# Performance work log

Hardware: AMD Instinct MI355X
Metric: run time of the kernel (lower is better)

The kernel has to match this reference:

```python
import jax
import jax.numpy as jnp
from jax import lax


D_MODEL = 4096
BATCH = 2
SEQ = 8192
DEPTH = 2

HEAD_DIM = 128
MIX_WIDTH = D_MODEL
A_HEADS = MIX_WIDTH // (2 * HEAD_DIM)
B_HEADS = MIX_WIDTH // (2 * HEAD_DIM)
A_WIDTH = A_HEADS * HEAD_DIM
B_WIDTH = B_HEADS * HEAD_DIM
HGRN_CHUNK = 64
SB_Q_BLOCK = 128
NSA_HEADS = MIX_WIDTH // HEAD_DIM
NSA_KV_HEADS = 4
NSA_GROUP = NSA_HEADS // NSA_KV_HEADS
KV_WIDTH = NSA_KV_HEADS * HEAD_DIM
CMP_LEN = 32
CMP_STRIDE = 16
SLC_LEN = 64
SLC_TOP = 16
WINDOW = 512
NSA_Q_BLOCK = 64
N_MEM = 256
XA_HEADS = 4
XA_WIDTH = XA_HEADS * HEAD_DIM
D_FF = ((8 * D_MODEL // 3 + 255) // 256) * 256
CONV_W = 3
ROPE_THETA = 10000.0
DN_ALPHA = (2 * DEPTH) ** 0.25
DN_BETA = (8 * DEPTH) ** -0.25
N_EVEN = (DEPTH + 1) // 2
N_ODD = DEPTH // 2
LN_EPS = 1e-5
RMS_EPS = 1e-6
NEG_INF = -1e30
FORCE_SCORE = 1e9


def layer_norm(x, g, b):
    xf = x.astype(jnp.float32)
    mu = jnp.mean(xf, axis=-1, keepdims=True)
    var = jnp.mean(jnp.square(xf - mu), axis=-1, keepdims=True)
    y = (xf - mu) * lax.rsqrt(var + LN_EPS) * g.astype(jnp.float32) + b.astype(jnp.float32)
    return y.astype(x.dtype)


def rope(t, pos):
    half = t.shape[-1] // 2
    inv_freq = ROPE_THETA ** (-jnp.arange(half, dtype=jnp.float32) / half)
    ang = pos.astype(jnp.float32)[:, None] * inv_freq[None, :]
    cos = jnp.cos(ang)[None, :, None, :]
    sin = jnp.sin(ang)[None, :, None, :]
    tf = t.astype(jnp.float32)
    t1, t2 = tf[..., :half], tf[..., half:]
    return jnp.concatenate([t1 * cos - t2 * sin, t2 * cos + t1 * sin], axis=-1).astype(t.dtype)


def masked_softmax(s, mask):
    s = jnp.where(mask, s, NEG_INF)
    return jnp.where(mask, jax.nn.softmax(s, axis=-1), 0.0)


def hgrn2_chunked(q, f_logit, i, lb):
    B, S, H, Dk = q.shape
    Dv = i.shape[-1]
    C = HGRN_CHUNK
    NC = S // C
    zf = f_logit.astype(jnp.float32)
    log_f = jnp.log(lb + (1.0 - lb) * jax.nn.sigmoid(zf))
    k = (1.0 - lb) * jax.nn.sigmoid(-zf)

    def chunks(t):
        return t.reshape(B, NC, C, H, t.shape[-1]).transpose(1, 0, 3, 2, 4)

    qc = chunks(q.astype(jnp.float32))
    kc = chunks(k)
    vc = chunks(i.astype(jnp.float32))
    bc = jnp.cumsum(chunks(log_f), axis=3)
    causal = jnp.tril(jnp.ones((C, C), dtype=bool))[:, :, None]

    def step(state, inp):
        q_, k_, v_, b_ = inp
        diff = b_[:, :, :, None, :] - b_[:, :, None, :, :]
        decay = jnp.exp(jnp.where(causal, diff, -jnp.inf))
        scores = jnp.einsum('bhtd,bhtsd->bhts', q_, decay * k_[:, :, None, :, :])
        o = jnp.einsum('bhts,bhsv->bhtv', scores, v_)
        o = o + jnp.einsum('bhtd,bhdv->bhtv', q_ * jnp.exp(b_), state)
        b_last = b_[:, :, -1, :]
        k_dec = k_ * jnp.exp(b_last[:, :, None, :] - b_)
        state = state * jnp.exp(b_last)[..., None] + jnp.einsum('bhsd,bhsv->bhdv', k_dec, v_)
        return state, o

    state0 = jnp.zeros((B, H, Dk, Dv), jnp.float32)
    _, o = lax.scan(step, state0, (qc, kc, vc, bc))
    return o.transpose(1, 0, 3, 2, 4).reshape(B, S, H, Dv)


def stick_breaking_attention(q, k, v):
    B, S, H, Dh = q.shape
    nb = S // SB_Q_BLOCK
    scale = Dh ** -0.5
    key_pos = jnp.arange(S)
    qb = q.reshape(B, nb, SB_Q_BLOCK, H, Dh).transpose(1, 0, 3, 2, 4)

    def block(args):
        q_blk, bi = args
        z = jnp.einsum('bhqd,bshd->bhqs', q_blk, k, preferred_element_type=jnp.float32) * scale
        t = bi * SB_Q_BLOCK + jnp.arange(SB_Q_BLOCK)
        mask = key_pos[None, :] < t[:, None]
        log_1m = jnp.where(mask, jax.nn.log_sigmoid(-z), 0.0)
        rev = lax.cumsum(log_1m, axis=3, reverse=True) - log_1m
        w = jnp.where(mask, jnp.exp(jax.nn.log_sigmoid(z) + rev), 0.0)
        return jnp.einsum('bhqs,bshd->bqhd', w.astype(v.dtype), v)

    out = lax.map(block, (qb, jnp.arange(nb)))
    return out.transpose(1, 0, 2, 3, 4).reshape(B, S, H, Dh)


def hgrn_stickbreak_mixer(h, w_in, lb, norm_w, w_out):
    B, S, _ = h.shape
    proj = h @ w_in
    cuts = [A_WIDTH, 2 * A_WIDTH, 3 * A_WIDTH, 4 * A_WIDTH, 4 * A_WIDTH + B_WIDTH, 4 * A_WIDTH + 2 * B_WIDTH]
    a_q, a_f, a_i, a_g, b_q, b_k, b_v = jnp.split(proj, cuts, axis=-1)

    def heads(t, n):
        return t.reshape(B, S, n, HEAD_DIM)

    o_a = hgrn2_chunked(heads(a_q, A_HEADS), heads(a_f, A_HEADS), heads(a_i, A_HEADS),
                        lb.reshape(A_HEADS, HEAD_DIM))
    gate = jax.nn.silu(heads(a_g, A_HEADS).astype(jnp.float32))
    o_a = o_a * lax.rsqrt(jnp.mean(jnp.square(o_a), axis=-1, keepdims=True) + RMS_EPS) \
        * norm_w.astype(jnp.float32) * gate
    o_b = stick_breaking_attention(heads(b_q, B_HEADS), heads(b_k, B_HEADS), heads(b_v, B_HEADS))
    o = jnp.concatenate([o_a.astype(h.dtype).reshape(B, S, A_WIDTH), o_b.reshape(B, S, B_WIDTH)], axis=-1)
    return o @ w_out


def compress_blocks(t, pos_emb, w1, w2, n_cmp):
    idx = jnp.arange(n_cmp)[:, None] * CMP_STRIDE + jnp.arange(CMP_LEN)[None, :]
    blocks = t[:, idx] + pos_emb[None, None, :, None, :]
    hid = jax.nn.gelu(jnp.einsum('bnlgd,lde->bnge', blocks, w1), approximate=False)
    return jnp.einsum('bnge,ef->bngf', hid, w2)


def nsa_mixer(h, w_in, cmp_pos, cmp_w1, cmp_w2, w_out, pos):
    B, S, _ = h.shape
    G, R, Dh = NSA_KV_HEADS, NSA_GROUP, HEAD_DIM
    scale = Dh ** -0.5
    proj = h @ w_in
    q_w = NSA_HEADS * Dh
    cuts = [q_w + j * KV_WIDTH for j in range(7)]
    q, kc, vc, ks, vs, kw, vw, gl = jnp.split(proj, cuts, axis=-1)
    q = q.reshape(B, S, NSA_HEADS, Dh)
    q_nope = q.reshape(B, S, G, R, Dh)
    q_rot = rope(q, pos).reshape(B, S, G, R, Dh)
    kc, vc, ks, vs, kw, vw = [t.reshape(B, S, G, Dh) for t in (kc, vc, ks, vs, kw, vw)]
    ks = rope(ks, pos)
    kw = rope(kw, pos)
    gates = jax.nn.sigmoid(gl.astype(jnp.float32)).reshape(B, S, G, R, 3)

    n_cmp = (S - CMP_LEN) // CMP_STRIDE + 1
    k_cmp = compress_blocks(kc, cmp_pos[0], cmp_w1[0], cmp_w2[0], n_cmp)
    v_cmp = compress_blocks(vc, cmp_pos[1], cmp_w1[1], cmp_w2[1], n_cmp)
    cmp_start = jnp.arange(n_cmp) * CMP_STRIDE
    cmp_end = cmp_start + CMP_LEN - 1
    n_slc = S // SLC_LEN
    n_top = min(SLC_TOP, n_slc)
    slc_start = jnp.arange(n_slc) * SLC_LEN
    overlap = ((cmp_start[:, None] < slc_start[None, :] + SLC_LEN)
               & (cmp_start[:, None] + CMP_LEN > slc_start[None, :])).astype(jnp.float32)
    k_blocks = ks.reshape(B, n_slc, SLC_LEN, G, Dh).transpose(0, 3, 1, 2, 4)
    v_blocks = vs.reshape(B, n_slc, SLC_LEN, G, Dh).transpose(0, 3, 1, 2, 4)
    b_ix = jnp.arange(B)[:, None, None, None]
    g_ix = jnp.arange(G)[None, :, None, None]
    kw_pad = jnp.pad(kw, ((0, 0), (WINDOW, 0), (0, 0), (0, 0)))
    vw_pad = jnp.pad(vw, ((0, 0), (WINDOW, 0), (0, 0), (0, 0)))
    QB = NSA_Q_BLOCK
    nb = S // QB

    def block(bi):
        q0 = bi * QB
        t = q0 + jnp.arange(QB)
        qr = lax.dynamic_slice_in_dim(q_rot, q0, QB, axis=1)
        qn = lax.dynamic_slice_in_dim(q_nope, q0, QB, axis=1)
        gt = lax.dynamic_slice_in_dim(gates, q0, QB, axis=1)
        s_c = jnp.einsum('bqgrd,bngd->bgrqn', qn, k_cmp, preferred_element_type=jnp.float32) * scale
        p_c = masked_softmax(s_c, cmp_end[None, :] <= t[:, None])
        o_c = jnp.einsum('bgrqn,bngd->bqgrd', p_c.astype(v_cmp.dtype), v_cmp)
        imp = jnp.einsum('bgrqn,nj->bgqj', p_c, overlap)
        cur = t // SLC_LEN
        j = jnp.arange(n_slc)
        forced = (j[None, :] == 0) | (j[None, :] == cur[:, None]) | (j[None, :] == cur[:, None] - 1)
        allowed = j[None, :] * SLC_LEN <= t[:, None]
        score = jnp.where(forced, FORCE_SCORE, jnp.where(allowed, imp, -1.0))
        _, idx = lax.top_k(score, n_top)
        k_sel = k_blocks[b_ix, g_ix, idx]
        v_sel = v_blocks[b_ix, g_ix, idx]
        tok = idx[..., None] * SLC_LEN + jnp.arange(SLC_LEN)
        smask = (tok <= t[None, None, :, None, None]).reshape(B, G, 1, QB, n_top * SLC_LEN)
        s_s = jnp.einsum('bqgrd,bgqkld->bgrqkl', qr, k_sel, preferred_element_type=jnp.float32) * scale
        p_s = masked_softmax(s_s.reshape(B, G, R, QB, n_top * SLC_LEN), smask)
        o_s = jnp.einsum('bgrqkl,bgqkld->bqgrd',
                         p_s.reshape(B, G, R, QB, n_top, SLC_LEN).astype(v_sel.dtype), v_sel)
        kwb = lax.dynamic_slice_in_dim(kw_pad, q0, QB + WINDOW, axis=1)
        vwb = lax.dynamic_slice_in_dim(vw_pad, q0, QB + WINDOW, axis=1)
        kp = q0 - WINDOW + jnp.arange(QB + WINDOW)
        wmask = (kp[None, :] >= 0) & (kp[None, :] <= t[:, None]) & (kp[None, :] > t[:, None] - WINDOW)
        s_w = jnp.einsum('bqgrd,bkgd->bgrqk', qr, kwb, preferred_element_type=jnp.float32) * scale
        p_w = masked_softmax(s_w, wmask)
        o_w = jnp.einsum('bgrqk,bkgd->bqgrd', p_w.astype(vwb.dtype), vwb)
        out = gt[..., 0:1] * o_c + gt[..., 1:2] * o_s + gt[..., 2:3] * o_w
        return out.astype(h.dtype)

    o = lax.map(block, jnp.arange(nb))
    o = o.transpose(1, 0, 2, 3, 4, 5).reshape(B, S, NSA_HEADS * Dh)
    return o @ w_out


def memory_cross_attention(h, mem, w_q, w_kv, w_o):
    B, S, _ = h.shape
    q = (h @ w_q).reshape(B, S, XA_HEADS, HEAD_DIM)
    kv = (mem @ w_kv).reshape(mem.shape[0], mem.shape[1], 2, XA_HEADS, HEAD_DIM)
    k, v = kv[:, :, 0], kv[:, :, 1]
    s = jnp.einsum('bshd,bmhd->bhsm', q, k, preferred_element_type=jnp.float32) * HEAD_DIM ** -0.5
    p = jax.nn.softmax(s, axis=-1)
    o = jnp.einsum('bhsm,bmhd->bshd', p.astype(v.dtype), v).reshape(B, S, XA_WIDTH)
    return o @ w_o


def conv_glu_ffn(h, w_up, conv_w, w_down):
    S = h.shape[1]
    a, u = jnp.split(h @ w_up, 2, axis=-1)
    a_pad = jnp.pad(a, ((0, 0), (CONV_W - 1, 0), (0, 0)))
    c = conv_w[CONV_W - 1] * a
    for tap in range(CONV_W - 1):
        c = c + conv_w[tap] * a_pad[:, tap:tap + S]
    return (jax.nn.gelu(c, approximate=False) * u) @ w_down


# ... rest of the reference not shown
```

## Files before the change

kernel.hip:

```cpp
#include <hip/hip_runtime.h>
#include <cstdio>
#include <cstdint>
namespace pg8 {
#define PG8_LAS __attribute__((address_space(3)))
typedef unsigned short bf16_t;
typedef short bf16x8 __attribute__((ext_vector_type(8)));
typedef float f32x4 __attribute__((ext_vector_type(4)));
typedef unsigned u32x4 __attribute__((ext_vector_type(4)));
constexpr int BM = 256, BK = 64, HALF = 128, HTB = HALF * BK * 2  , STAGE_BYTES = 8 * HTB, NXCD = 8, WGM = 8;

__host__ __device__ __forceinline__ int lds_byte(int r, int c) { const int st = (r >> 4) * 2 + (c >> 5), rr = r & 15, cc = c & 31, ob = rr * 64 + cc * 2; return st * 1024 + (ob ^ (((ob >> 9) & 1) << 5)); }
__host__ __device__ __forceinline__ void stage_rc(int b, int& R, int& C) { const int st = b / 1024, sb = b % 1024, swz = sb ^ (((sb >> 9) & 1) << 5); R = (st >> 1) * 16 + swz / 64; C = (st & 1) * 32 + (swz % 64) / 2; }
__host__ __device__ __forceinline__ int perm32(int rho) { const int n = rho >> 4, i = rho & 15; return 8 * (i >> 2) + 4 * n + (i & 3); }

struct Unit { int pm, pn; };
struct Gemm { const bf16_t* A; const bf16_t* Bt; int M, N, K; };

struct StaticOrder {
    int nM, nN, nwg, G, c;
    __host__ __device__ void init(int M, int N, int G_, int c_) { nM = M / BM; nN = N / BM; nwg = nM * nN; G = G_; c = c_; }
    __host__ __device__ bool next(int i, Unit& u) const {
        const long L = (long)i * G + c; if (L >= nwg) return false;
        int wgid = (int)L; { const int q = nwg / NXCD, r = nwg % NXCD, xcd = wgid % NXCD, off = wgid / NXCD; wgid = (xcd < r ? xcd * (q + 1) : r * (q + 1) + (xcd - r) * q) + off; }
        const int nig = WGM * nN, gid = wgid / nig, fm = gid * WGM, gsz = (nM - fm) < WGM ? (nM - fm) : WGM;
// ... 610 lines not shown
__device__ __forceinline__ void attn_finish(f32x16& p0, f32x16& p1, f32x16* o, float& m_reg, float& l_reg, LAS float* wsc, int vb, int r32, int hi) {
  float alpha; softmax_tile(p0, p1, m_reg, l_reg, alpha);
  rescale_o(o, alpha, wsc, r32, hi);
  bf16x8 pa0, pa1, pa2, pa3; pack_p(p0, p1, pa0, pa1, pa2, pa3);
  pv_d0(o, vb, pa0, pa1, pa2, pa3);
}
__device__ __forceinline__ void load_q(bf16x8* qr, const bf16* Qw) {
#pragma unroll
  for (int d0 = 0; d0 < 8; ++d0) qr[d0] = *(const bf16x8*)(Qw + d0 * 16);
}

struct Frame {
    LAS unsigned char* lds;
    unsigned char* ws;
    int tid, lane, wave, G, bid;
    __device__ __forceinline__ void fresh() { int t = threadIdx.x; asm volatile("" : "+v"(t)); tid = t; lane = t & 63; wave = __builtin_amdgcn_readfirstlane(t >> 6);
        int g_ = gridDim.x, b_ = blockIdx.x; asm volatile("" : "+s"(g_), "+s"(b_)); G = g_; bid = b_; }
};
struct Args { const float* in[19]; float* out; unsigned char* ws; int ph_lo, ph_hi; };
enum { IN_X = 0, IN_MEM, IN_AB_W_IN, IN_HGRN_LB, IN_HGRN_NW, IN_AB_W_OUT, IN_NSA_W_IN, IN_NSA_CMP_POS, IN_NSA_CMP_W1, IN_NSA_CMP_W2, IN_NSA_W_OUT,
       IN_XA_WQ, IN_XA_WKV, IN_XA_WO, IN_FFN_UP, IN_FFN_CONV, IN_FFN_DOWN, IN_LN_G, IN_LN_B };

__device__ __forceinline__ void p0_transpose_item(const float* W, int K, int N, bf16* WT, LAS float* scr, int item, int lane) {
    const int nblk = N / 32, kb = item / nblk, nb = item % nblk, k0 = 64 * kb, n0 = 32 * nb;
#pragma unroll 8
    for (int i = 0; i < 32; ++i) { const int kk = 2 * i + (lane >> 5); scr[kk * 33 + (lane & 31)] = W[(size_t)(k0 + kk) * N + n0 + (lane & 31)]; }
    LDS_WAIT(); asm volatile("" ::: "memory");
    const int c = lane & 7;
#pragma unroll
    for (int j = 0; j < 4; ++j) { const int n = (lane >> 3) + 8 * j; const LAS float* s = scr + (8 * c) * 33 + n;
        v4u o; o.x = pk2(s[0 * 33], s[1 * 33]); o.y = pk2(s[2 * 33], s[3 * 33]); o.z = pk2(s[4 * 33], s[5 * 33]); o.w = pk2(s[6 * 33], s[7 * 33]);
        *(GAS v4u*)(WT + (size_t)(n0 + n) * K + k0 + 8 * c) = o; }
    LDS_WAIT(); asm volatile("" ::: "memory");
}
__device__ __forceinline__ void p0_transpose_item_fold(const float* W, int K, int N, bf16* WT, LAS float* scr, int item, int lane, const float* g, const float* b, long long* cs, long long* b2) {
    const int nblk = N / 32, kb = item / nblk, nb = item % nblk, k0 = 64 * kb, n0 = 32 * nb;
#pragma unroll 8
    for (int i = 0; i < 32; ++i) { const int kk = 2 * i + (lane >> 5); scr[kk * 33 + (lane & 31)] = W[(size_t)(k0 + kk) * N + n0 + (lane & 31)]; }
    LDS_WAIT(); asm volatile("" ::: "memory");
    const int c = lane & 7;
    const f32x4 g0 = *(const f32x4*)(g + k0 + 8 * c), g1 = *(const f32x4*)(g + k0 + 8 * c + 4), b0 = *(const f32x4*)(b + k0 + 8 * c), b1 = *(const f32x4*)(b + k0 + 8 * c + 4);
    const float gg[8] = {g0.x, g0.y, g0.z, g0.w, g1.x, g1.y, g1.z, g1.w}, bb[8] = {b0.x, b0.y, b0.z, b0.w, b1.x, b1.y, b1.z, b1.w};
#pragma unroll
    for (int j = 0; j < 4; ++j) { const int n = (lane >> 3) + 8 * j; const LAS float* s = scr + (8 * c) * 33 + n;
        float sc = 0.f, sb = 0.f; unsigned w[4];
#pragma unroll
        for (int q = 0; q < 4; ++q) { const float x0 = s[(2 * q) * 33], x1 = s[(2 * q + 1) * 33]; const unsigned r0 = f2bf(x0 * gg[2 * q]), r1 = f2bf(x1 * gg[2 * q + 1]);
            w[q] = r0 | (r1 << 16); sc += bf2f((unsigned short)r0) + bf2f((unsigned short)r1); sb += x0 * bb[2 * q] + x1 * bb[2 * q + 1]; }
        *(GAS v4u*)(WT + (size_t)(n0 + n) * K + k0 + 8 * c) = (v4u){w[0], w[1], w[2], w[3]};
        sc += __shfl_xor(sc, 1); sc += __shfl_xor(sc, 2); sc += __shfl_xor(sc, 4); sb += __shfl_xor(sb, 1); sb += __shfl_xor(sb, 2); sb += __shfl_xor(sb, 4);
        if (c == 0) { atomicAdd((unsigned long long*)(cs + n0 + n), (unsigned long long)(long long)rintf(sc * pg8::FOLD_SCALE)); atomicAdd((unsigned long long*)(b2 + n0 + n), (unsigned long long)(long long)rintf(sb * pg8::FOLD_SCALE)); } }
    LDS_WAIT(); asm volatile("" ::: "memory");
}
__device__ __forceinline__ void transpose_mat_fold(Frame& F, const float* W, int K, int N, bf16* WT, const float* g, const float* b, long long* cs, long long* b2) {
    LAS float* scr = (LAS float*)(F.lds + RING_OFF + F.wave * 16384);
    const int gw = F.bid * NWAVES + F.wave, NGW = F.G * NWAVES;
    const int nitems = (K / 64) * (N / 32);
    for (int it = gw; it < nitems; it += NGW) p0_transpose_item_fold(W, K, N, WT, scr, it, F.lane, g, b, cs, b2);
}
__device__ __forceinline__ void transpose_mat(Frame& F, const float* W, int K, int N, bf16* WT) {
    LAS float* scr = (LAS float*)(F.lds + RING_OFF + F.wave * 16384);
    const int gw = F.bid * NWAVES + F.wave, NGW = F.G * NWAVES;
    const int nitems = (K / 64) * (N / 32);
    for (int it = gw; it < nitems; it += NGW) p0_transpose_item(W, K, N, WT, scr, it, F.lane);
}
__device__ __forceinline__ void cvt_flat(Frame& F, const float* src, bf16* dst, long n8) {
    for (long i = (long)F.bid * NTHR + F.tid; i < n8; i += (long)F.G * NTHR) {
        const f32x4 a = *(const f32x4*)(src + i * 8), b = *(const f32x4*)(src + i * 8 + 4);
        v4u o; o.x = pk2(a.x, a.y); o.y = pk2(a.z, a.w); o.z = pk2(b.x, b.y); o.w = pk2(b.z, b.w);
        *(v4u*)(dst + i * 8) = o; }
}
__device__ __forceinline__ void p0_prologue(Frame& F, const Args& A) {
    unsigned char* ws = F.ws;
    transpose_mat(F, A.in[IN_AB_W_IN], DM, AB_IN, (bf16*)(ws + WS_W_ABIN));
    transpose_mat(F, A.in[IN_AB_W_OUT], DM, DM, (bf16*)(ws + WS_W_ABOUT));
    long long* cs = (long long*)(ws + WS_FOLD); long long* b2 = cs + FO_N;
    transpose_mat_fold(F, A.in[IN_NSA_W_IN], DM, NSA_IN, (bf16*)(ws + WS_W_NSAIN), A.in[IN_LN_G] + 2 * DM, A.in[IN_LN_B] + 2 * DM, cs + FO_NSA, b2 + FO_NSA);
    transpose_mat(F, A.in[IN_NSA_W_OUT], DM, DM, (bf16*)(ws + WS_W_NSAOUT));
    for (int l = 0; l < 2; ++l) {
        transpose_mat_fold(F, A.in[IN_XA_WQ] + (size_t)l * DM * XW, DM, XW, (bf16*)(ws + WS_W_XQ) + (size_t)l * XW * DM, A.in[IN_LN_G] + (size_t)(3 * l) * DM, A.in[IN_LN_B] + (size_t)(3 * l) * DM, cs + FO_XQ + l * XW, b2 + FO_XQ + l * XW);
        transpose_mat(F, A.in[IN_XA_WKV] + (size_t)l * DM * 2 * XW, DM, 2 * XW, (bf16*)(ws + WS_W_XKV) + (size_t)l * 2 * XW * DM);
        transpose_mat(F, A.in[IN_XA_WO] + (size_t)l * XW * DM, XW, DM, (bf16*)(ws + WS_W_XO) + (size_t)l * DM * XW);
        transpose_mat_fold(F, A.in[IN_FFN_UP] + (size_t)l * DM * DFF2, DM, DFF2, (bf16*)(ws + WS_W_UP) + (size_t)l * DFF2 * DM, A.in[IN_LN_G] + (size_t)(3 * l + 1) * DM, A.in[IN_LN_B] + (size_t)(3 * l + 1) * DM, cs + FO_UP + l * DFF2, b2 + FO_UP + l * DFF2);
        transpose_mat(F, A.in[IN_FFN_DOWN] + (size_t)l * DFF * DM, DFF, DM, (bf16*)(ws + WS_W_DOWN) + (size_t)l * DM * DFF);
        transpose_mat(F, A.in[IN_NSA_CMP_W1] + (size_t)l * 32 * HD * HD, 32 * HD, HD, (bf16*)(ws + WS_W_C1) + (size_t)l * HD * 32 * HD);
        transpose_mat(F, A.in[IN_NSA_CMP_W2] + (size_t)l * HD * HD, HD, HD, (bf16*)(ws + WS_W_C2) + (size_t)l * HD * HD);
    }
    cvt_flat(F, A.in[IN_X], (bf16*)(ws + WS_HB), (long)MTOK * DM / 8);
    cvt_flat(F, A.in[IN_MEM], (bf16*)(ws + WS_MEMB), (long)BATCH * NMEM * DM / 8);
    { v4u z = {0u, 0u, 0u, 0u}; v4u* p = (v4u*)((bf16*)(ws + WS_W_NSAIN) + (size_t)NSA_IN * DM); const long n = (long)(NSA_INP - NSA_IN) * DM / 8;
      for (long i = (long)F.bid * NTHR + F.tid; i < n; i += (long)F.G * NTHR) p[i] = z; }
    { float* tab = (float*)(ws + WS_ROPE);
      for (int i = F.bid * NTHR + F.tid; i < SEQ * 64; i += F.G * NTHR) { const int t = i >> 6, d = i & 63;
          float sn, cs; sincosf((float)t * powf(10000.0f, -(float)d * (1.0f / 64.0f)), &sn, &cs); tab[(size_t)t * 128 + d] = cs; tab[(size_t)t * 128 + 64 + d] = sn; } }
    { const float* lbp = A.in[IN_HGRN_LB]; float* lbo = (float*)(ws + WS_LB);
      for (int i = F.bid * NTHR + F.tid; i < A_W; i += F.G * NTHR) { const float a = lbp[i], b = lbp[A_W + i], m = fmaxf(a, b), ea = __expf(a - m), eb = __expf(b - m); lbo[i] = ea / (ea + eb); } }
}

__device__ __forceinline__ void ln_phase(Frame& F, const bf16* Y, const float* g, const float* b, float* h32) {
    const int gw = F.bid * NWAVES + F.wave, NGW = F.G * NWAVES;
    for (int m = gw; m < MTOK; m += NGW) {
        const v4u* yr = (const v4u*)(Y + (size_t)m * DM) + F.lane;
        float v[8][8]; float s = 0.f;
#pragma unroll
        for (int j = 0; j < 8; ++j) { const v4u x = yr[64 * j];
            v[j][0] = bflo(x.x); v[j][1] = bfhi(x.x); v[j][2] = bflo(x.y); v[j][3] = bfhi(x.y); v[j][4] = bflo(x.z); v[j][5] = bfhi(x.z); v[j][6] = bflo(x.w); v[j][7] = bfhi(x.w);
#pragma unroll
            for (int q = 0; q < 8; ++q) s += v[j][q]; }
        const float mean = wave_sum(s) * (1.f / DM); float s2 = 0.f;
#pragma unroll
        for (int j = 0; j < 8; ++j)
#pragma unroll
            for (int q = 0; q < 8; ++q) { v[j][q] -= mean; s2 += v[j][q] * v[j][q]; }
        const float rstd = 1.f / sqrtf(wave_sum(s2) * (1.f / DM) + LN_EPS);
#pragma unroll
        for (int j = 0; j < 8; ++j) { const int c0 = 8 * F.lane + 512 * j;
            const f32x4 g0 = *(const f32x4*)(g + c0), g1 = *(const f32x4*)(g + c0 + 4), b0 = *(const f32x4*)(b + c0), b1 = *(const f32x4*)(b + c0 + 4);
            f32x4 r0, r1;
            r0.x = v[j][0] * rstd * g0.x + b0.x; r0.y = v[j][1] * rstd * g0.y + b0.y; r0.z = v[j][2] * rstd * g0.z + b0.z; r0.w = v[j][3] * rstd * g0.w + b0.w;
            r1.x = v[j][4] * rstd * g1.x + b1.x; r1.y = v[j][5] * rstd * g1.y + b1.y; r1.z = v[j][6] * rstd * g1.z + b1.z; r1.w = v[j][7] * rstd * g1.w + b1.w;
            *(f32x4*)(h32 + (size_t)m * DM + c0) = r0; *(f32x4*)(h32 + (size_t)m * DM + c0 + 4) = r1; }
    }
}

__device__ __forceinline__ void convglu_phase(Frame& F, const bf16* UP, const float* cw, bf16* Gm) {
    constexpr int NCG = DFF / 8, RB = 16, NRB = MTOK / RB;
    const long nitems = (long)NCG * NRB;
    for (long it = (long)F.bid * NTHR + F.tid; it < nitems; it += (long)F.G * NTHR) {
        const int cg = (int)(it % NCG), rb = (int)(it / NCG), c0 = cg * 8, t0 = rb * RB;
        float w0[8], w1[8], w2[8];
#pragma unroll
        for (int j = 0; j < 8; ++j) { w0[j] = cw[c0 + j]; w1[j] = cw[DFF + c0 + j]; w2[j] = cw[2 * DFF + c0 + j]; }
        float am2[8], am1[8];
        if ((t0 & (SEQ - 1)) == 0) {
#pragma unroll
            for (int j = 0; j < 8; ++j) { am2[j] = 0.f; am1[j] = 0.f; }
        } else {
// ... 412 lines not shown
#pragma unroll
                for (int d0 = 0; d0 < 4; ++d0) *(LAS float*)(lds + ((wid * 32 + orow) * 128 + d0 * 32 + r32) * 4) = o[d0][r] * fc[r]; }
            LDS_WAIT(); __syncthreads();
            { const int tok = tid >> 4, j8 = (tid & 15) * 8; f32x4 s0 = {0.f, 0.f, 0.f, 0.f}, s1 = {0.f, 0.f, 0.f, 0.f};
#pragma unroll
              for (int w = 0; w < 8; ++w) { const LAS f32x4* pp = (const LAS f32x4*)(lds + ((w * 32 + tok) * 128 + j8) * 4); s0 += pp[0]; s1 += pp[1]; }
              f32x4* dst = (f32x4*)(IMP + ((rowb + t0 + tok) * NSA_G + g) * NSLC + j8); dst[0] = s0; dst[1] = s1; }
            LDS_WAIT(); __syncthreads();
        } else {
#pragma unroll
            for (int r = 0; r < 16; ++r) { const int orow = crow(r, hi); const float fc = wsc[32 + orow];
                const size_t off = (MODE == 2) ? (rowb + t0 + 4 * wid + (orow >> 3)) * DM + (g * NSA_R + (orow & 7)) * HD + r32 : (rowb + t0 + orow) * DM + head * HD + r32;
#pragma unroll
                for (int d0 = 0; d0 < 4; ++d0) {
                    if (MODE == 0) O32[off + d0 * 32] = o[d0][r] * fc;
                    else if (MODE == 2) { if (!probe_nostore) O32[off + d0 * 32] += o[d0][r] * fc; }
                    else Ob[off + d0 * 32] = (bf16)f2bf(O32[off + d0 * 32] + o[d0][r] * fc); } }
            LDS_WAIT();
        }
    }
}
__device__ __forceinline__ void nsa_topk_phase(Frame& F, const float* IMP, unsigned* SEL) {
    LAS float* sc = (LAS float*)(F.lds + F.wave * 1024);
    const int gw = F.bid * NWAVES + F.wave, NGW = F.G * NWAVES, lane = F.lane;
    for (int it = gw; it < MTOK * NSA_G; it += NGW) {
        const int m = it / NSA_G, t = m & (SEQ - 1), cur = t >> 6;
        const float* ip = IMP + (size_t)it * NSLC;
        const float a0 = ip[lane], a1 = ip[64 + lane];
        sc[lane] = a0; sc[64 + lane] = a1; LDS_WAIT();
        const int j0 = lane, j1 = lane + 64;
        const bool f0 = (j0 == 0) || (j0 == cur) || (j0 == cur - 1), f1 = (j1 == cur) || (j1 == cur - 1);
        const bool c0 = !f0 && j0 <= cur, c1 = !f1 && j1 <= cur;
        const int nforced = cur >= 2 ? 3 : cur + 1, slots = NTOP - nforced;
        int rk0 = 0, rk1 = 0;
        const int ncand_hi = cur < NSLC ? cur : NSLC - 1;
        for (int i = 1; i <= ncand_hi; ++i) {
            const bool fi = (i == cur) || (i == cur - 1); if (fi) continue;
            const float v = sc[i];
            rk0 += (v > a0 || (v == a0 && i < j0)) ? 1 : 0; rk1 += (v > a1 || (v == a1 && i < j1)) ? 1 : 0;
        }
        const bool s0 = (f0 && j0 <= cur) || (c0 && rk0 < slots), s1 = (f1 && j1 <= cur) || (c1 && rk1 < slots);
        const unsigned long long m0 = __ballot(s0), m1 = __ballot(s1);
        if (lane == 0) { v4u w = {(unsigned)m0, (unsigned)(m0 >> 32), (unsigned)m1, (unsigned)(m1 >> 32)}; *(v4u*)(SEL + (size_t)it * 4) = w; }
        LDS_WAIT();
    }
}

#ifndef STAGE
#define STAGE 3
#endif
#define ZERO_OB_PHASE PH_BEGIN { v4u z = {0u, 0u, 0u, 0u}; v4u* p = (v4u*)Ob; const long n = (long)MTOK * DM / 8; \
            for (long i = (long)F.bid * NTHR + F.tid; i < n; i += (long)F.G * NTHR) p[i] = z; } PH_END
#define MIXER0_PHASES \
    PH_BEGIN { const long long* fs_ = (const long long*)(ws + WS_FOLD); float* fd_ = (float*)(ws + WS_FOLDF); \
               for (int i = F.bid * NTHR + F.tid; i < 2 * FO_N; i += F.G * NTHR) { const long long v = fs_[i]; fd_[i] = (float)(int)(v >> 32) + (float)(unsigned)v * pg8::FOLD_INV; } } \
             REP(10) hgrn_phase_a(F, BIG, (const float*)(ws + WS_LB), (bf16*)(ws + WS_QT), (bf16*)(ws + WS_OINTRA), (bf16*)(ws + WS_DS), (float*)(ws + WS_DEC)); \
             REP(11) sb_phase(F, BIG, Ob); PH_END \
    PH_BEGIN REP(12) hgrn_phase_b(F, (const bf16*)(ws + WS_DS), (const float*)(ws + WS_DEC), (bf16*)(ws + WS_SPREV)); PH_END \
    PH_BEGIN REP(13) hgrn_phase_c(F, BIG, (const bf16*)(ws + WS_QT), (const bf16*)(ws + WS_OINTRA), (const bf16*)(ws + WS_SPREV), args.in[IN_HGRN_NW], Ob); PH_END
#if STAGE <= 2
#define MIXER1_PHASES ZERO_OB_PHASE
#else
#define MIXER1_PHASES \
    PH_BEGIN REP(14) { nsa_rope_phase(F, BIG, (const float*)(ws + WS_ROPE), (bf16*)(ws + WS_QROT), (bf16*)(ws + WS_KSROT), (bf16*)(ws + WS_KWROT), (bf16*)(ws + WS_OVL)); \
             nsa_compress_phase(F, BIG, args.in[IN_NSA_CMP_POS], (const bf16*)(ws + WS_W_C1), (const bf16*)(ws + WS_W_C2), (bf16*)(ws + WS_KCMP), (bf16*)(ws + WS_VCMP)); } PH_END \
    PH_BEGIN { REP(15) nsa_attn_phase<0>(F, BIG, BIG, (const bf16*)(ws + WS_KCMP), (const bf16*)(ws + WS_VCMP), nullptr, (float*)(ws + WS_O32), nullptr, nullptr); \
             REP(15) nsa_attn_phase<1>(F, BIG, BIG, (const bf16*)(ws + WS_KCMP), (const bf16*)(ws + WS_OVL), nullptr, nullptr, (float*)(ws + WS_IMP), nullptr); } PH_END \
    PH_BEGIN REP(16) nsa_topk_phase(F, (const float*)(ws + WS_IMP), (unsigned*)(ws + WS_SEL)); PH_END \
    PH_BEGIN REP(18) nsa_attn_phase<2>(F, BIG, (const bf16*)(ws + WS_QROT), (const bf16*)(ws + WS_KSROT), nullptr, (const unsigned*)(ws + WS_SEL), (float*)(ws + WS_O32), nullptr, nullptr, r_ > 0); PH_END \
    PH_BEGIN REP(17) nsa_attn_phase<3>(F, BIG, (const bf16*)(ws + WS_QROT), (const bf16*)(ws + WS_KWROT), nullptr, nullptr, (float*)(ws + WS_O32), nullptr, Ob); PH_END
#endif
#ifndef REPMASK
#define REPMASK 0u
#endif
#define REP(gid) for (int r_ = 0; r_ <= (int)((REPMASK >> (gid)) & 1u); ++r_)
#define PH_BEGIN if (pc >= lo && pc < hi) { F.fresh();
#define PH_END   if (pc + 1 < hi) { XcdBarrier bb_ = bar; asm volatile("" : "+s"(bb_.bar), "+s"(bb_.x)); xcd_barrier(bb_); } } ++pc;
template <int l>
__device__ __forceinline__ void layer_body(Frame& F, const Args& args, const XcdBarrier& bar, int& pc, const int lo, const int hi) {
    unsigned char* ws = args.ws;
    bf16* HB = (bf16*)(ws + WS_HB); bf16* Y = (bf16*)(ws + WS_Y); float* H32 = args.out;
    bf16* BIG = (bf16*)(ws + WS_BIG); bf16* Gm = (bf16*)(ws + WS_G); bf16* Ob = (bf16*)(ws + WS_O);
    bf16* XQ = (bf16*)(ws + WS_XQ); bf16* XO = (bf16*)(ws + WS_XO);
#define RS(k) ((long long*)(ws + WS_RSUM) + (size_t)(k) * MTOK * 2)
#define LNG(k) (args.in[IN_LN_G] + (size_t)(k) * DM)
#define LNB(k) (args.in[IN_LN_B] + (size_t)(k) * DM)
    const float* cs = (const float*)(ws + WS_FOLDF); const float* b2 = cs + FO_N;
        PH_BEGIN REP(1) {
            const int N = l == 0 ? AB_IN : NSA_INP;
            pg8::StaticOrder S; S.init(MTOK, N, F.G, F.bid);
            if (l == 0) { pg8::Gemm g{HB, (const bf16*)(ws + WS_W_ABIN), MTOK, N, DM}; pg8::EpiBf16<0> E{BIG, N, nullptr, 0, 0, 1.f};
                pg8::gemm_phase<pg8::EpiBf16<0>, pg8::StaticOrder, PG8_ALIGN, PG8_SP2>(F.lds + RING_OFF, g, S, E); }
            else { pg8::Gemm g{Y, (const bf16*)(ws + WS_W_NSAIN), MTOK, N, DM}; pg8::EpiBf16Ln E{BIG, N, RS(2), cs + FO_NSA, b2 + FO_NSA};
                pg8::gemm_phase<pg8::EpiBf16Ln, pg8::StaticOrder, PG8_ALIGN, PG8_SP2>(F.lds + RING_OFF, g, S, E); }
        } PH_END
#if STAGE <= 1
        ZERO_OB_PHASE
#else
        if (l == 0) {
            MIXER0_PHASES
        } else {
            MIXER1_PHASES
        }
#endif
        PH_BEGIN REP(2) {
            pg8::Gemm g{Ob, l == 0 ? (const bf16*)(ws + WS_W_ABOUT) : (const bf16*)(ws + WS_W_NSAOUT), MTOK, DM, DM};
            pg8::StaticOrder S; S.init(MTOK, DM, F.G, F.bid);
            if (l == 0) { pg8::EpiRes0 E{Y, HB, DM, DN_ALPHA, RS(0)};
                pg8::gemm_phase<pg8::EpiRes0, pg8::StaticOrder, PG8_ALIGN, PG8_SP2>(F.lds + RING_OFF, g, S, E); }
            else { pg8::EpiResLn2 E{Y, RS(2), LNG(2), LNB(2), DM, DN_ALPHA, RS(3)};
                pg8::gemm_phase<pg8::EpiResLn2, pg8::StaticOrder, PG8_ALIGN, PG8_SP2>(F.lds + RING_OFF, g, S, E); }
        } PH_END
        PH_BEGIN REP(3) {
            {   pg8::Gemm g{Y, (const bf16*)(ws + WS_W_XQ) + (size_t)l * XW * DM, MTOK, XW, DM};
                pg8::RangeOrder S; S.init(MTOK, XW, 0, 128, F.bid);
                pg8::EpiBf16Ln E{XQ, XW, RS(3 * l), cs + FO_XQ + l * XW, b2 + FO_XQ + l * XW};
                pg8::gemm_phase<pg8::EpiBf16Ln, pg8::RangeOrder, PG8_ALIGN, PG8_SP2>(F.lds + RING_OFF, g, S, E); }
            {   pg8::Gemm g{(const bf16*)(ws + WS_MEMB), (const bf16*)(ws + WS_W_XKV) + (size_t)l * 2 * XW * DM, BATCH * NMEM, 2 * XW, DM};
                pg8::RangeOrder S; S.init(BATCH * NMEM, 2 * XW, 128, 8, F.bid);
                pg8::EpiBf16<0> E{(bf16*)(ws + WS_XKV) + (size_t)l * BATCH * NMEM * 2 * XW, 2 * XW, nullptr, 0, 0, 1.f};
                pg8::gemm_phase<pg8::EpiBf16<0>, pg8::RangeOrder, PG8_ALIGN, PG8_SP2>(F.lds + RING_OFF, g, S, E); }
        } PH_END
        PH_BEGIN REP(9) xattn_phase(F, XQ, (const bf16*)(ws + WS_XKV) + (size_t)l * BATCH * NMEM * 2 * XW, XO); PH_END
        PH_BEGIN REP(4) {
            pg8::Gemm g{XO, (const bf16*)(ws + WS_W_XO) + (size_t)l * DM * XW, MTOK, DM, XW};
            pg8::StaticOrder S; S.init(MTOK, DM, F.G, F.bid);
            pg8::EpiResLn2 E{Y, RS(3 * l), LNG(3 * l), LNB(3 * l), DM, DN_ALPHA, RS(3 * l + 1)};
            pg8::gemm_phase<pg8::EpiResLn2, pg8::StaticOrder, PG8_ALIGN, PG8_SP2>(F.lds + RING_OFF, g, S, E);
        } PH_END
        PH_BEGIN REP(5) {
#if (REPMASK >> 22) & 1
            if (r_ > 0) { XcdBarrier bb_ = bar; asm volatile("" : "+s"(bb_.bar), "+s"(bb_.x)); xcd_barrier(bb_); }
#endif
            pg8::Gemm g{Y, (const bf16*)(ws + WS_W_UP) + (size_t)l * DFF2 * DM, MTOK, DFF2, DM};
            pg8::StaticOrder S; S.init(MTOK, DFF2, F.G, F.bid);
            pg8::EpiBf16Ln E{BIG, DFF2, RS(3 * l + 1), cs + FO_UP + l * DFF2, b2 + FO_UP + l * DFF2};
            pg8::gemm_phase<pg8::EpiBf16Ln, pg8::StaticOrder, PG8_ALIGN, PG8_SP2>(F.lds + RING_OFF, g, S, E);
        } PH_END
#if (REPMASK >> 20) & 1
        PH_BEGIN {
            pg8::Gemm g{HB, (const bf16*)(ws + WS_W_UP) + (size_t)l * DFF2 * DM, MTOK, DFF2, DM};
            pg8::ZeroOrder S; S.init(MTOK, DFF2, F.G, F.bid);
            pg8::EpiBf16<0> E{Gm, DFF2, nullptr, 0, 0, 1.f};
            pg8::gemm_phase<pg8::EpiBf16<0>, pg8::ZeroOrder, PG8_ALIGN, PG8_SP2>(F.lds + RING_OFF, g, S, E);
        } PH_END
#endif
        PH_BEGIN REP(8) convglu_phase(F, BIG, args.in[IN_FFN_CONV] + (size_t)l * 3 * DFF, Gm); PH_END
        PH_BEGIN REP(6) {
            pg8::Gemm g{Gm, (const bf16*)(ws + WS_W_DOWN) + (size_t)l * DM * DFF, MTOK, DM, DFF};
            pg8::StaticOrder S; S.init(MTOK, DM, F.G, F.bid);
            pg8::EpiResLn2 E{Y, RS(3 * l + 1), LNG(3 * l + 1), LNB(3 * l + 1), DM, DN_ALPHA, RS(3 * l + 2)};
            pg8::gemm_phase<pg8::EpiResLn2, pg8::StaticOrder, PG8_ALIGN, PG8_SP2>(F.lds + RING_OFF, g, S, E);
        } PH_END
        if (l == 1) { PH_BEGIN REP(7) ln_phase(F, Y, LNG(5), LNB(5), H32); PH_END }
#undef RS
#undef LNG
#undef LNB
}
__global__ void __launch_bounds__(NTHR, 2) mega_fwd(Args args) {
    extern __shared__ __attribute__((aligned(16))) unsigned char lds_raw[];
    Frame F;
    F.lds = (LAS unsigned char*)lds_raw; F.ws = args.ws;
    F.tid = threadIdx.x; F.lane = F.tid & 63; F.wave = __builtin_amdgcn_readfirstlane(F.tid >> 6); F.G = gridDim.x;
    unsigned char* ws = args.ws;
    gu32* ctl = (gu32*)(ws + WS_CTL);
    for (int u = F.tid; u < (LDS_BYTES - LDSCTL_OFF) / 4; u += NTHR) ((LAS unsigned*)(F.lds + LDSCTL_OFF))[u] = 0u;
    __syncthreads();
    volatile LAS unsigned* MISC = (volatile LAS unsigned*)(F.lds + MISC_OFF);
    XcdBarrier bar = xcd_barrier_post((unsigned*)(ctl + CW_BAR), MISC + 8);
    const int lo = args.ph_lo, hi = args.ph_hi; int pc = 0;
    bf16* HB = (bf16*)(ws + WS_HB); bf16* Y = (bf16*)(ws + WS_Y); float* H32 = args.out;
    bf16* BIG = (bf16*)(ws + WS_BIG); bf16* Gm = (bf16*)(ws + WS_G); bf16* Ob = (bf16*)(ws + WS_O);
    bf16* XQ = (bf16*)(ws + WS_XQ); bf16* XO = (bf16*)(ws + WS_XO);

    PH_BEGIN REP(0) p0_prologue(F, args); PH_END

#if (REPMASK >> 21) & 1
    for (int e_ = 0; e_ < 40; ++e_) { PH_BEGIN PH_END }
#endif
    layer_body<0>(F, args, bar, pc, lo, hi);
    layer_body<1>(F, args, bar, pc, lo, hi);
}

extern "C" void kernel_launch(void* const* d_in, const int* in_sizes, int n_in, void* d_out, int out_size, void* d_ws, size_t ws_size, hipStream_t stream) {
    static int grid = 0;
    if (grid == 0) {
        if (n_in != 19 || in_sizes[0] != MTOK * DM || out_size != MTOK * DM || ws_size < WS_END) {
            fprintf(stderr, "kernel_launch: shape mismatch n_in %d in0 %d out %d ws %zu (need %zu)\n", n_in, n_in > 0 ? in_sizes[0] : -1, out_size, ws_size, (size_t)WS_END); grid = -1; return; }
        int dev = 0, cus = 0, per_cu = 0;
        if (hipGetDevice(&dev) != hipSuccess || hipDeviceGetAttribute(&cus, hipDeviceAttributeMultiprocessorCount, dev) != hipSuccess) { grid = -1; return; }
        if (hipFuncSetAttribute((const void*)mega_fwd, hipFuncAttributeMaxDynamicSharedMemorySize, LDS_BYTES) != hipSuccess) { fprintf(stderr, "kernel_launch: hipFuncSetAttribute failed\n"); grid = -1; return; }
        if (hipOccupancyMaxActiveBlocksPerMultiprocessor(&per_cu, (const void*)mega_fwd, NTHR, LDS_BYTES) != hipSuccess || per_cu < 1)
            fprintf(stderr, "kernel_launch: note: occupancy query reports %d workgroups per CU\n", per_cu);
        (void)hipGetLastError();
        grid = cus;
    }
    if (grid < 0) return;
    if (hipMemsetAsync((char*)d_ws + WS_CTL, 0, CTL_ZERO_BYTES, stream) != hipSuccess) { fprintf(stderr, "kernel_launch: memset failed\n"); return; }
    Args a{};
    for (int i = 0; i < 19; ++i) a.in[i] = (const float*)d_in[i];
// ... 6 lines not shown
```

Before: 14.02 ms.

## Defer weight transposes into later phases on idle workgroups

Moves several fp32-to-bf16 weight transpose/fold conversions (NSA, layer-1 xattn/FFN, FFN down) out of the serial prologue. They now run inside later GEMM phases on workgroup ranges assumed to sit idle, such as the small KV GEMM phase. Fold finalization is split per weight group and scheduled just before its first consumer. This aims to shorten the prologue by overlapping conversion with compute, at the risk of extending those phases if the chosen workgroups are not actually idle.

```diff
diff --git a/kernel.hip b/kernel.hip
--- a/kernel.hip
+++ b/kernel.hip
@@ -686,17 +686,39 @@
         if (c == 0) { atomicAdd((unsigned long long*)(cs + n0 + n), (unsigned long long)(long long)rintf(sc * pg8::FOLD_SCALE)); atomicAdd((unsigned long long*)(b2 + n0 + n), (unsigned long long)(long long)rintf(sb * pg8::FOLD_SCALE)); } }
     LDS_WAIT(); asm volatile("" ::: "memory");
 }
-__device__ __forceinline__ void transpose_mat_fold(Frame& F, const float* W, int K, int N, bf16* WT, const float* g, const float* b, long long* cs, long long* b2) {
+__device__ __forceinline__ void transpose_mat_fold(Frame& F, const float* W, int K, int N, bf16* WT, const float* g, const float* b, long long* cs, long long* b2, int c0 = 0, int nw = 1 << 30, int part = 0, int nparts = 1) {
+    if (F.bid < c0 || F.bid >= c0 + nw) return;
     LAS float* scr = (LAS float*)(F.lds + RING_OFF + F.wave * 16384);
-    const int gw = F.bid * NWAVES + F.wave, NGW = F.G * NWAVES;
-    const int nitems = (K / 64) * (N / 32);
-    for (int it = gw; it < nitems; it += NGW) p0_transpose_item_fold(W, K, N, WT, scr, it, F.lane, g, b, cs, b2);
-}
-__device__ __forceinline__ void transpose_mat(Frame& F, const float* W, int K, int N, bf16* WT) {
+    const int nwg = nw < F.G ? nw : F.G, gw = (F.bid - c0) * NWAVES + F.wave, NGW = nwg * NWAVES;
+    const int nitems = (K / 64) * (N / 32), ilo = (int)((long)nitems * part / nparts), ihi = (int)((long)nitems * (part + 1) / nparts);
+    for (int it = ilo + gw; it < ihi; it += NGW) p0_transpose_item_fold(W, K, N, WT, scr, it, F.lane, g, b, cs, b2);
+}
+__device__ __forceinline__ void transpose_mat(Frame& F, const float* W, int K, int N, bf16* WT, int c0 = 0, int nw = 1 << 30) {
+    if (F.bid < c0 || F.bid >= c0 + nw) return;
     LAS float* scr = (LAS float*)(F.lds + RING_OFF + F.wave * 16384);
-    const int gw = F.bid * NWAVES + F.wave, NGW = F.G * NWAVES;
+    const int nwg = nw < F.G ? nw : F.G, gw = (F.bid - c0) * NWAVES + F.wave, NGW = nwg * NWAVES;
     const int nitems = (K / 64) * (N / 32);
     for (int it = gw; it < nitems; it += NGW) p0_transpose_item(W, K, N, WT, scr, it, F.lane);
+}
+__device__ __forceinline__ void fold_finalize(Frame& F, int lo, int n) {
+    const long long* fs = (const long long*)(F.ws + WS_FOLD); float* fd = (float*)(F.ws + WS_FOLDF);
+    for (int i = F.bid * NTHR + F.tid; i < 2 * n; i += F.G * NTHR) { const int j = (i < n) ? lo + i : FO_N + lo + (i - n); const long long v = fs[j]; fd[j] = (float)(int)(v >> 32) + (float)(unsigned)v * pg8::FOLD_INV; }
+}
+enum { CJ_DOWN0, CJ_NSA, CJ_L1A, CJ_L1B, CJ_DOWN1 };
+template <int JOB>
+__device__ __forceinline__ void convert_job(Frame& F, const Args& A, int c0, int nw) {
+    unsigned char* ws = F.ws; long long* cs = (long long*)(ws + WS_FOLD); long long* b2 = cs + FO_N;
+    if (JOB == CJ_DOWN0 || JOB == CJ_DOWN1) { const int l = JOB == CJ_DOWN1; transpose_mat(F, A.in[IN_FFN_DOWN] + (size_t)l * DFF * DM, DFF, DM, (bf16*)(ws + WS_W_DOWN) + (size_t)l * DM * DFF, c0, nw); }
+    if (JOB == CJ_NSA) {
+        transpose_mat_fold(F, A.in[IN_NSA_W_IN], DM, NSA_IN, (bf16*)(ws + WS_W_NSAIN), A.in[IN_LN_G] + 2 * DM, A.in[IN_LN_B] + 2 * DM, cs + FO_NSA, b2 + FO_NSA, c0, nw);
+        transpose_mat(F, A.in[IN_NSA_W_OUT], DM, DM, (bf16*)(ws + WS_W_NSAOUT), c0, nw); }
+    if (JOB == CJ_L1A || JOB == CJ_L1B) { const int l = 1;
+        if (JOB == CJ_L1A) {
+            transpose_mat_fold(F, A.in[IN_XA_WQ] + (size_t)l * DM * XW, DM, XW, (bf16*)(ws + WS_W_XQ) + (size_t)l * XW * DM, A.in[IN_LN_G] + (size_t)(3 * l) * DM, A.in[IN_LN_B] + (size_t)(3 * l) * DM, cs + FO_XQ + l * XW, b2 + FO_XQ + l * XW, c0, nw);
+            transpose_mat(F, A.in[IN_XA_WKV] + (size_t)l * DM * 2 * XW, DM, 2 * XW, (bf16*)(ws + WS_W_XKV) + (size_t)l * 2 * XW * DM, c0, nw);
+            transpose_mat(F, A.in[IN_XA_WO] + (size_t)l * XW * DM, XW, DM, (bf16*)(ws + WS_W_XO) + (size_t)l * DM * XW, c0, nw); }
+        transpose_mat_fold(F, A.in[IN_FFN_UP] + (size_t)l * DM * DFF2, DM, DFF2, (bf16*)(ws + WS_W_UP) + (size_t)l * DFF2 * DM, A.in[IN_LN_G] + (size_t)(3 * l + 1) * DM, A.in[IN_LN_B] + (size_t)(3 * l + 1) * DM,
+                           cs + FO_UP + l * DFF2, b2 + FO_UP + l * DFF2, c0, nw, JOB == CJ_L1A ? 0 : 1, 2); }
 }
 __device__ __forceinline__ void cvt_flat(Frame& F, const float* src, bf16* dst, long n8) {
     for (long i = (long)F.bid * NTHR + F.tid; i < n8; i += (long)F.G * NTHR) {
@@ -706,17 +728,15 @@
 }
 __device__ __forceinline__ void p0_prologue(Frame& F, const Args& A) {
     unsigned char* ws = F.ws;
+    long long* cs = (long long*)(ws + WS_FOLD); long long* b2 = cs + FO_N;
     transpose_mat(F, A.in[IN_AB_W_IN], DM, AB_IN, (bf16*)(ws + WS_W_ABIN));
     transpose_mat(F, A.in[IN_AB_W_OUT], DM, DM, (bf16*)(ws + WS_W_ABOUT));
-    long long* cs = (long long*)(ws + WS_FOLD); long long* b2 = cs + FO_N;
-    transpose_mat_fold(F, A.in[IN_NSA_W_IN], DM, NSA_IN, (bf16*)(ws + WS_W_NSAIN), A.in[IN_LN_G] + 2 * DM, A.in[IN_LN_B] + 2 * DM, cs + FO_NSA, b2 + FO_NSA);
-    transpose_mat(F, A.in[IN_NSA_W_OUT], DM, DM, (bf16*)(ws + WS_W_NSAOUT));
-    for (int l = 0; l < 2; ++l) {
+    { const int l = 0;
         transpose_mat_fold(F, A.in[IN_XA_WQ] + (size_t)l * DM * XW, DM, XW, (bf16*)(ws + WS_W_XQ) + (size_t)l * XW * DM, A.in[IN_LN_G] + (size_t)(3 * l) * DM, A.in[IN_LN_B] + (size_t)(3 * l) * DM, cs + FO_XQ + l * XW, b2 + FO_XQ + l * XW);
         transpose_mat(F, A.in[IN_XA_WKV] + (size_t)l * DM * 2 * XW, DM, 2 * XW, (bf16*)(ws + WS_W_XKV) + (size_t)l * 2 * XW * DM);
         transpose_mat(F, A.in[IN_XA_WO] + (size_t)l * XW * DM, XW, DM, (bf16*)(ws + WS_W_XO) + (size_t)l * DM * XW);
-        transpose_mat_fold(F, A.in[IN_FFN_UP] + (size_t)l * DM * DFF2, DM, DFF2, (bf16*)(ws + WS_W_UP) + (size_t)l * DFF2 * DM, A.in[IN_LN_G] + (size_t)(3 * l + 1) * DM, A.in[IN_LN_B] + (size_t)(3 * l + 1) * DM, cs + FO_UP + l * DFF2, b2 + FO_UP + l * DFF2);
-        transpose_mat(F, A.in[IN_FFN_DOWN] + (size_t)l * DFF * DM, DFF, DM, (bf16*)(ws + WS_W_DOWN) + (size_t)l * DM * DFF);
+        transpose_mat_fold(F, A.in[IN_FFN_UP] + (size_t)l * DM * DFF2, DM, DFF2, (bf16*)(ws + WS_W_UP) + (size_t)l * DFF2 * DM, A.in[IN_LN_G] + (size_t)(3 * l + 1) * DM, A.in[IN_LN_B] + (size_t)(3 * l + 1) * DM, cs + FO_UP + l * DFF2, b2 + FO_UP + l * DFF2); }
+    for (int l = 0; l < 2; ++l) {
         transpose_mat(F, A.in[IN_NSA_CMP_W1] + (size_t)l * 32 * HD * HD, 32 * HD, HD, (bf16*)(ws + WS_W_C1) + (size_t)l * HD * 32 * HD);
         transpose_mat(F, A.in[IN_NSA_CMP_W2] + (size_t)l * HD * HD, HD, HD, (bf16*)(ws + WS_W_C2) + (size_t)l * HD * HD);
     }
@@ -1235,8 +1255,7 @@
 #define ZERO_OB_PHASE PH_BEGIN { v4u z = {0u, 0u, 0u, 0u}; v4u* p = (v4u*)Ob; const long n = (long)MTOK * DM / 8; \
             for (long i = (long)F.bid * NTHR + F.tid; i < n; i += (long)F.G * NTHR) p[i] = z; } PH_END
 #define MIXER0_PHASES \
-    PH_BEGIN { const long long* fs_ = (const long long*)(ws + WS_FOLD); float* fd_ = (float*)(ws + WS_FOLDF); \
-               for (int i = F.bid * NTHR + F.tid; i < 2 * FO_N; i += F.G * NTHR) { const long long v = fs_[i]; fd_[i] = (float)(int)(v >> 32) + (float)(unsigned)v * pg8::FOLD_INV; } } \
+    PH_BEGIN { fold_finalize(F, FO_XQ, XW); fold_finalize(F, FO_UP, DFF2); } \
              REP(10) hgrn_phase_a(F, BIG, (const float*)(ws + WS_LB), (bf16*)(ws + WS_QT), (bf16*)(ws + WS_OINTRA), (bf16*)(ws + WS_DS), (float*)(ws + WS_DEC)); \
              REP(11) sb_phase(F, BIG, Ob); PH_END \
     PH_BEGIN REP(12) hgrn_phase_b(F, (const bf16*)(ws + WS_DS), (const float*)(ws + WS_DEC), (bf16*)(ws + WS_SPREV)); PH_END \
@@ -1245,7 +1264,7 @@
 #define MIXER1_PHASES ZERO_OB_PHASE
 #else
 #define MIXER1_PHASES \
-    PH_BEGIN REP(14) { nsa_rope_phase(F, BIG, (const float*)(ws + WS_ROPE), (bf16*)(ws + WS_QROT), (bf16*)(ws + WS_KSROT), (bf16*)(ws + WS_KWROT), (bf16*)(ws + WS_OVL)); \
+    PH_BEGIN { fold_finalize(F, FO_XQ + XW, XW); } REP(14) { nsa_rope_phase(F, BIG, (const float*)(ws + WS_ROPE), (bf16*)(ws + WS_QROT), (bf16*)(ws + WS_KSROT), (bf16*)(ws + WS_KWROT), (bf16*)(ws + WS_OVL)); \
              nsa_compress_phase(F, BIG, args.in[IN_NSA_CMP_POS], (const bf16*)(ws + WS_W_C1), (const bf16*)(ws + WS_W_C2), (bf16*)(ws + WS_KCMP), (bf16*)(ws + WS_VCMP)); } PH_END \
     PH_BEGIN { REP(15) nsa_attn_phase<0>(F, BIG, BIG, (const bf16*)(ws + WS_KCMP), (const bf16*)(ws + WS_VCMP), nullptr, (float*)(ws + WS_O32), nullptr, nullptr); \
              REP(15) nsa_attn_phase<1>(F, BIG, BIG, (const bf16*)(ws + WS_KCMP), (const bf16*)(ws + WS_OVL), nullptr, nullptr, (float*)(ws + WS_IMP), nullptr); } PH_END \
@@ -1275,7 +1294,8 @@
             if (l == 0) { pg8::Gemm g{HB, (const bf16*)(ws + WS_W_ABIN), MTOK, N, DM}; pg8::EpiBf16<0> E{BIG, N, nullptr, 0, 0, 1.f};
                 pg8::gemm_phase<pg8::EpiBf16<0>, pg8::StaticOrder, PG8_ALIGN, PG8_SP2>(F.lds + RING_OFF, g, S, E); }
             else { pg8::Gemm g{Y, (const bf16*)(ws + WS_W_NSAIN), MTOK, N, DM}; pg8::EpiBf16Ln E{BIG, N, RS(2), cs + FO_NSA, b2 + FO_NSA};
-                pg8::gemm_phase<pg8::EpiBf16Ln, pg8::StaticOrder, PG8_ALIGN, PG8_SP2>(F.lds + RING_OFF, g, S, E); }
+                pg8::gemm_phase<pg8::EpiBf16Ln, pg8::StaticOrder, PG8_ALIGN, PG8_SP2>(F.lds + RING_OFF, g, S, E);
+                if (r_ == 0) convert_job<CJ_L1A>(F, args, 64, 192); }
         } PH_END
 #if STAGE <= 1
         ZERO_OB_PHASE
@@ -1303,8 +1323,9 @@
                 pg8::RangeOrder S; S.init(BATCH * NMEM, 2 * XW, 128, 8, F.bid);
                 pg8::EpiBf16<0> E{(bf16*)(ws + WS_XKV) + (size_t)l * BATCH * NMEM * 2 * XW, 2 * XW, nullptr, 0, 0, 1.f};
                 pg8::gemm_phase<pg8::EpiBf16<0>, pg8::RangeOrder, PG8_ALIGN, PG8_SP2>(F.lds + RING_OFF, g, S, E); }
+            if (r_ == 0) { if (l == 0) convert_job<CJ_DOWN0>(F, args, 136, 120); else convert_job<CJ_L1B>(F, args, 136, 120); }
         } PH_END
-        PH_BEGIN REP(9) xattn_phase(F, XQ, (const bf16*)(ws + WS_XKV) + (size_t)l * BATCH * NMEM * 2 * XW, XO); PH_END
+        PH_BEGIN { if (l == 1) fold_finalize(F, FO_UP + DFF2, DFF2); } REP(9) xattn_phase(F, XQ, (const bf16*)(ws + WS_XKV) + (size_t)l * BATCH * NMEM * 2 * XW, XO); PH_END
         PH_BEGIN REP(4) {
             pg8::Gemm g{XO, (const bf16*)(ws + WS_W_XO) + (size_t)l * DM * XW, MTOK, DM, XW};
             pg8::StaticOrder S; S.init(MTOK, DM, F.G, F.bid);
@@ -1319,6 +1340,7 @@
             pg8::StaticOrder S; S.init(MTOK, DFF2, F.G, F.bid);
             pg8::EpiBf16Ln E{BIG, DFF2, RS(3 * l + 1), cs + FO_UP + l * DFF2, b2 + FO_UP + l * DFF2};
             pg8::gemm_phase<pg8::EpiBf16Ln, pg8::StaticOrder, PG8_ALIGN, PG8_SP2>(F.lds + RING_OFF, g, S, E);
+            if (r_ == 0) { if (l == 0) convert_job<CJ_NSA>(F, args, 128, 128); else convert_job<CJ_DOWN1>(F, args, 128, 128); }
         } PH_END
 #if (REPMASK >> 20) & 1
         PH_BEGIN {
@@ -1328,7 +1350,7 @@
             pg8::gemm_phase<pg8::EpiBf16<0>, pg8::ZeroOrder, PG8_ALIGN, PG8_SP2>(F.lds + RING_OFF, g, S, E);
         } PH_END
 #endif
-        PH_BEGIN REP(8) convglu_phase(F, BIG, args.in[IN_FFN_CONV] + (size_t)l * 3 * DFF, Gm); PH_END
+        PH_BEGIN { if (l == 0) fold_finalize(F, FO_NSA, NSA_INP); } REP(8) convglu_phase(F, BIG, args.in[IN_FFN_CONV] + (size_t)l * 3 * DFF, Gm); PH_END
         PH_BEGIN REP(6) {
             pg8::Gemm g{Gm, (const bf16*)(ws + WS_W_DOWN) + (size_t)l * DM * DFF, MTOK, DM, DFF};
             pg8::StaticOrder S; S.init(MTOK, DM, F.G, F.bid);
```

Result: no change. 13.87 ms (-1.1%).
